# Performance work log

Hardware: AMD Instinct MI355X
Metric: run time of the kernel (lower is better)

Reference implementation:

```python
"""Hybrid decoder block (Griffin-style parallel gated branches).

One layer: pre-RMSNorm -> single combined input projection whose columns are
partitioned into (A) DSA-style sparse attention (token indexer + top-k gathered
keys, QK-norm, shared T5 relative-position bias), (B) chunked causal gMLP
spatial gating unit, and two per-channel sigmoid branch gates. Each branch is
projected to D_MODEL, merged by its gate, then one output projection and a
residual add; followed by pre-RMSNorm SwiGLU FFN with a residual add.

Input  x: (BATCH, SEQ, D_MODEL) float32
Output  : (BATCH, SEQ, D_MODEL)
"""
import math
import jax, jax.numpy as jnp
from jax import lax
import numpy as np

D_MODEL = 2048
BATCH = 4
SEQ = 2048
DEPTH = 1

N_HEADS_A = 8
HEAD_DIM_A = 128
WIDTH_A = N_HEADS_A * HEAD_DIM_A
N_IDX_HEADS = 16
IDX_DIM = 64
TOPK_MAX = 256
Q_BLOCK = 128
N_GROUPS_B = 8
GROUP_DIM_B = 128
WIDTH_B = N_GROUPS_B * GROUP_DIM_B
CHUNK = 128
D_FF = ((8 * D_MODEL + 3 * 256 - 1) // (3 * 256)) * 256
N_BUCKETS = 32
MAX_DISTANCE = 128
EPS = 1e-6
IN_SPLITS = (WIDTH_A, WIDTH_A, WIDTH_A, N_IDX_HEADS * IDX_DIM, IDX_DIM, N_IDX_HEADS,
             WIDTH_B, WIDTH_B, D_MODEL, D_MODEL)
D_IN = sum(IN_SPLITS)


def _rmsnorm(x, g):
    xf = x.astype(jnp.float32)
    y = xf * lax.rsqrt(jnp.mean(xf * xf, axis=-1, keepdims=True) + EPS)
    return (y * g.astype(jnp.float32)).astype(x.dtype)


def _t5_bucket(dist):
    max_exact = N_BUCKETS // 2
    d = jnp.maximum(dist.astype(jnp.float32), 1.0)
    large = max_exact + (jnp.log(d / max_exact) / math.log(MAX_DISTANCE / max_exact)
                         * (N_BUCKETS - max_exact)).astype(jnp.int32)
    large = jnp.minimum(large, N_BUCKETS - 1)
    return jnp.where(dist < max_exact, dist, large)


def _split_cols(proj):
    offs = np.cumsum(IN_SPLITS)[:-1].tolist()
    return jnp.split(proj, offs, axis=-1)


def _sparse_attention(q, k, v, q_idx, k_idx, w_idx, rel_bias):
    B, S = q.shape[0], q.shape[1]
    n_sel = min(TOPK_MAX, S // 4)
    n_blocks = S // Q_BLOCK
    scale = HEAD_DIM_A ** -0.5
    idx_scale = (IDX_DIM ** -0.5) * (N_IDX_HEADS ** -0.5)
    key_pos = jnp.arange(S, dtype=jnp.int32)
    b_ix = jnp.arange(B)[:, None, None]
    k_idx_f = k_idx.astype(jnp.float32)

    def block(i):
        t0 = i * Q_BLOCK
        qb = lax.dynamic_slice_in_dim(q, t0, Q_BLOCK, axis=1)
        qib = lax.dynamic_slice_in_dim(q_idx, t0, Q_BLOCK, axis=1).astype(jnp.float32)
        wib = lax.dynamic_slice_in_dim(w_idx, t0, Q_BLOCK, axis=1).astype(jnp.float32)
        q_pos = t0 + jnp.arange(Q_BLOCK, dtype=jnp.int32)
        head_scores = jax.nn.relu(jnp.einsum('bqhd,bsd->bqhs', qib, k_idx_f))
        score = jnp.einsum('bqhs,bqh->bqs', head_scores, wib) * idx_scale
        causal = key_pos[None, :] <= q_pos[:, None]
        score = jnp.where(causal[None], score, -jnp.inf)
        _, sel = lax.top_k(score, n_sel)
        k_sel = k[b_ix, sel]
        v_sel = v[b_ix, sel]
        dist = q_pos[None, :, None] - sel
        valid = dist >= 0
        bias = rel_bias[_t5_bucket(jnp.maximum(dist, 0))]
        logits = (jnp.einsum('bqhd,bqkhd->bhqk', qb, k_sel).astype(jnp.float32) * scale
                  + bias.astype(jnp.float32).transpose(0, 3, 1, 2))
        logits = jnp.where(valid[:, None], logits, -jnp.inf)
        p = jax.nn.softmax(logits, axis=-1).astype(v.dtype)
        return jnp.einsum('bhqk,bqkhd->bqhd', p, v_sel)

    out = lax.map(block, jnp.arange(n_blocks, dtype=jnp.int32))
    return out.transpose(1, 0, 2, 3, 4).reshape(B, S, WIDTH_A)


def _chunked_sgu(u, v, w_spatial, b_spatial, norm_g):
    B, S = u.shape[0], u.shape[1]
    v = _rmsnorm(v, norm_g)
    vc = v.reshape(B, S // CHUNK, CHUNK, N_GROUPS_B, GROUP_DIM_B)
    mask = jnp.tril(jnp.ones((CHUNK, CHUNK), dtype=bool))
    w = jnp.where(mask[None], w_spatial, 0.0)
    z = jnp.einsum('gts,bcsgd->bctgd', w, vc) + b_spatial.T[:, :, None]
    return u * z.reshape(B, S, WIDTH_B)


def setup_inputs(seed: int = 0) -> dict:
    key = jax.random.key(seed)
    ks = jax.random.split(key, 17)

    def nrm(k, shape, scale):
        return jax.random.normal(k, shape, jnp.float32) * scale

    return {
        "x": nrm(ks[0], (BATCH, SEQ, D_MODEL), 1.0),
        "norm1_g": 1.0 + nrm(ks[1], (DEPTH, D_MODEL), 0.02),
        "w_in": nrm(ks[2], (DEPTH, D_MODEL, D_IN), D_MODEL ** -0.5),
        "q_norm_g": 1.0 + nrm(ks[3], (DEPTH, HEAD_DIM_A), 0.02),
        "k_norm_g": 1.0 + nrm(ks[4], (DEPTH, HEAD_DIM_A), 0.02),
        "idx_k_norm_g": 1.0 + nrm(ks[5], (DEPTH, IDX_DIM), 0.02),
        "sgu_norm_g": 1.0 + nrm(ks[6], (DEPTH, WIDTH_B), 0.02),
        "w_spatial": nrm(ks[7], (DEPTH, N_GROUPS_B, CHUNK, CHUNK), 0.5 * CHUNK ** -0.5),
        "b_spatial": 1.0 + nrm(ks[8], (DEPTH, N_GROUPS_B, CHUNK), 0.1),
        "w_proj_a": nrm(ks[9], (DEPTH, WIDTH_A, D_MODEL), WIDTH_A ** -0.5),
        "w_proj_b": nrm(ks[10], (DEPTH, WIDTH_B, D_MODEL), WIDTH_B ** -0.5),
        "w_out": nrm(ks[11], (DEPTH, D_MODEL, D_MODEL), D_MODEL ** -0.5),
        "norm2_g": 1.0 + nrm(ks[12], (DEPTH, D_MODEL), 0.02),
        "w_ffn_gate": nrm(ks[13], (DEPTH, D_MODEL, D_FF), D_MODEL ** -0.5),
        "w_ffn_up": nrm(ks[14], (DEPTH, D_MODEL, D_FF), D_MODEL ** -0.5),
        "w_ffn_down": nrm(ks[15], (DEPTH, D_FF, D_MODEL), D_FF ** -0.5),
        "rel_bias": nrm(ks[16], (N_BUCKETS, N_HEADS_A), 0.5),
    }


def reference(x, norm1_g, w_in, q_norm_g, k_norm_g, idx_k_norm_g, sgu_norm_g,
              w_spatial, b_spatial, w_proj_a, w_proj_b, w_out, norm2_g,
              w_ffn_gate, w_ffn_up, w_ffn_down, rel_bias):
    B, S = x.shape[0], x.shape[1]
    for l in range(DEPTH):
        h = _rmsnorm(x, norm1_g[l])
        proj = h @ w_in[l]
        q, k, v, q_i, k_i, w_i, u_b, v_b, g_a, g_b = _split_cols(proj)
        q = _rmsnorm(q.reshape(B, S, N_HEADS_A, HEAD_DIM_A), q_norm_g[l])
        k = _rmsnorm(k.reshape(B, S, N_HEADS_A, HEAD_DIM_A), k_norm_g[l])
        v = v.reshape(B, S, N_HEADS_A, HEAD_DIM_A)
        q_i = q_i.reshape(B, S, N_IDX_HEADS, IDX_DIM)
        k_i = _rmsnorm(k_i, idx_k_norm_g[l])
        out_a = _sparse_attention(q, k, v, q_i, k_i, w_i, rel_bias)
        out_b = _chunked_sgu(jax.nn.gelu(u_b), jax.nn.gelu(v_b),
                             w_spatial[l], b_spatial[l], sgu_norm_g[l])
        merged = (jax.nn.sigmoid(g_a) * (out_a @ w_proj_a[l])
                  + jax.nn.sigmoid(g_b) * (out_b @ w_proj_b[l]))
        x = x + merged @ w_out[l]
        h = _rmsnorm(x, norm2_g[l])
        x = x + (jax.nn.silu(h @ w_ffn_gate[l]) * (h @ w_ffn_up[l])) @ w_ffn_down[l]
    return x
```

## Files before the change

kernel.hip:

```cpp
#include <hip/hip_runtime.h>
#include <hip/hip_cooperative_groups.h>
#include <cstdio>
#include <cstdint>
namespace cg = cooperative_groups;

#ifndef ONE_LAUNCH
#define ONE_LAUNCH 1
#endif
#ifndef REP_MASK
#define REP_MASK 0
#endif
#define NREP(k) (((REP_MASK >> (k)) & 1) ? 2 : 1)

#define LAS __attribute__((address_space(3)))
typedef unsigned short bf16;
typedef short bf16x8 __attribute__((ext_vector_type(8)));
typedef float f32x4 __attribute__((ext_vector_type(4)));
typedef float f32x16 __attribute__((ext_vector_type(16)));
typedef unsigned u32x4 __attribute__((ext_vector_type(4)));
typedef unsigned u32x2 __attribute__((ext_vector_type(2)));
typedef int i32x4 __attribute__((ext_vector_type(4)));
typedef int i32x8 __attribute__((ext_vector_type(8)));

constexpr int NB = 4, SEQ = 2048, DM = 2048, MTOK = NB * SEQ;
constexpr int WA = 1024, NH = 8, HD = 128, NIH = 16, IDXD = 64, WBW = 1024, NG = 8, CHUNK = 128;
constexpr int DFF = 5632, DIN = 10320, NIN = 10496;
constexpr float EPS = 1e-6f;
constexpr float LOG2E = 1.4426950408889634f;

constexpr size_t MiB = 1u << 20;
constexpr size_t WS_CTL = 0, CTL_BYTES = 144 * 1024;
constexpr size_t WS_KI = 1 * MiB;
constexpr size_t WS_WI = 2 * MiB;
constexpr size_t WS_WSP = 2 * MiB + 512 * 1024, WS_TBL = 2 * MiB + 768 * 1024;
constexpr size_t WS_MASK = 3 * MiB;
constexpr size_t WS_WIN = 5 * MiB;
constexpr size_t WS_MERGED = 5 * MiB;
constexpr size_t WS_SLAB = 5 * MiB;
constexpr size_t WS_WAB = 46 * MiB;
constexpr size_t WS_WOUT = 54 * MiB;
constexpr size_t WS_W1 = 62 * MiB;
constexpr size_t WS_W2 = 106 * MiB;
constexpr size_t WS_H1 = 128 * MiB;
constexpr size_t WS_OAB = 128 * MiB;
constexpr size_t WS_ACT = 128 * MiB;
constexpr size_t WS_Q = 160 * MiB, WS_K = 176 * MiB, WS_VT = 192 * MiB, WS_QI = 208 * MiB;
constexpr size_t WS_U = 224 * MiB, WS_VBT = 240 * MiB;
constexpr size_t WS_X1B = 224 * MiB;
constexpr size_t WS_GA = 256 * MiB, WS_GB = 288 * MiB;
constexpr size_t WS_END = 320 * MiB;
constexpr size_t OUT_H1F8 = 0, OUT_W8 = 16 * MiB;
constexpr size_t CTL_ROWSQ_VB = 0, CTL_ROWSQ2 = 32768, CTL_BAR = 65536, CTL_SEAM2 = 98304, CTL_PAIR = 131072;

constexpr int RING_BYTES = 131072, SCR_OFF = RING_BYTES, LDS_BYTES = 147456;

__device__ const unsigned char T5_BUCKET[128] = {0, 1, 2, 3, 4, 5, 6, 7, 8, 9, 10, 11, 12, 13, 14, 15, 16, 16, 16, 17, 17, 18, 18, 18, 19, 19, 19, 20, 20, 20, 20, 21, 21, 21, 21, 22, 22, 22, 22, 22, 23, 23, 23, 23, 23, 23, 24, 24, 24, 24, 24, 24, 25, 25, 25, 25, 25, 25, 25, 26, 26, 26, 26, 26, 26, 26, 26, 27, 27, 27, 27, 27, 27, 27, 27, 27, 27, 28, 28, 28, 28, 28, 28, 28, 28, 28, 28, 29, 29, 29, 29, 29, 29, 29, 29, 29, 29, 29, 29, 30, 30, 30, 30, 30, 30, 30, 30, 30, 30, 30, 30, 30, 30, 31, 31, 31, 31, 31, 31, 31, 31, 31, 31, 31, 31, 31, 31, 31};

__device__ __forceinline__ unsigned f2bf(float f) { unsigned u = __builtin_bit_cast(unsigned, f); return (u + 0x7fffu + ((u >> 16) & 1u)) >> 16; }
typedef float f32x2_t __attribute__((ext_vector_type(2))); typedef __bf16 bf16x2_t __attribute__((ext_vector_type(2)));
__device__ __forceinline__ unsigned pk2(float lo, float hi) { f32x2_t v = {lo, hi}; bf16x2_t b = __builtin_convertvector(v, bf16x2_t); return __builtin_bit_cast(unsigned, b); }
__device__ __forceinline__ float bf2f(unsigned v) { return __builtin_bit_cast(float, v << 16); }
__device__ __forceinline__ float sigmoidf_(float x) { return __builtin_amdgcn_rcpf(1.0f + __builtin_amdgcn_exp2f(-x * LOG2E)); }
__device__ __forceinline__ float gelu_tanh(float x) { const float t = x * (1.0f + 0.044715f * x * x) * (2.0f * 0.7978845608028654f); return x * sigmoidf_(t); }
__device__ __forceinline__ float wave_sum(float v) {
#pragma unroll
    for (int o = 1; o < 64; o <<= 1) v += __shfl_xor(v, o);
    return v;
}
__device__ __forceinline__ int rowoff16(int i) { return (i & 3) + 8 * (i >> 2); }
#define LDS_WAIT() asm volatile("s_waitcnt lgkmcnt(0)" ::: "memory")
#define LDS_BARRIER() do { asm volatile("s_waitcnt lgkmcnt(0)" ::: "memory"); __builtin_amdgcn_s_barrier(); asm volatile("" ::: "memory"); } while (0)
#define AT_WAIT_BARRIER() do { asm volatile("s_waitcnt vmcnt(0) lgkmcnt(0)" ::: "memory"); __builtin_amdgcn_s_barrier(); asm volatile("" ::: "memory"); } while (0)

namespace pg8 {
#define PG8_LAS __attribute__((address_space(3)))
typedef unsigned short bf16_t;
constexpr int BM = 256, BK = 64, HALF = 128, HTB = HALF * BK * 2, STAGE_BYTES = 8 * HTB, NXCD = 8, WGM = 8;
__host__ __device__ __forceinline__ int lds_byte(int r, int c) { const int st = (r >> 4) * 2 + (c >> 5), rr = r & 15, cc = c & 31, ob = rr * 64 + cc * 2; return st * 1024 + (ob ^ (((ob >> 9) & 1) << 5)); }
__host__ __device__ __forceinline__ void stage_rc(int b, int& R, int& C) { const int st = b / 1024, sb = b % 1024, swz = sb ^ (((sb >> 9) & 1) << 5); R = (st >> 1) * 16 + swz / 64; C = (st & 1) * 32 + (swz % 64) / 2; }
__host__ __device__ __forceinline__ int perm32(int rho) { const int n = rho >> 4, i = rho & 15; return 8 * (i >> 2) + 4 * n + (i & 3); }
struct Unit { int pm, pn; };
struct Gemm { const bf16_t* A; const bf16_t* Bt; int M, N, K, lda, ldb, T8 = 0; };
struct StaticOrder {
    int nM, nN, nwg, G, c;
    __host__ __device__ void init(int M, int N, int G_, int c_) { nM = M / BM; nN = N / BM; nwg = nM * nN; G = G_; c = c_; }
    __host__ __device__ bool next(int i, Unit& u) const {
        const long L = (long)i * G + c; if (L >= nwg) return false;
        int wgid = (int)L; { const int q = nwg / NXCD, r = nwg % NXCD, xcd = wgid % NXCD, off = wgid / NXCD; wgid = (xcd < r ? xcd * (q + 1) : r * (q + 1) + (xcd - r) * q) + off; }
        const int nig = WGM * nN, gid = wgid / nig, fm = gid * WGM, gsz = (nM - fm) < WGM ? (nM - fm) : WGM;
        u.pm = fm + ((wgid % nig) % gsz); u.pn = (wgid % nig) / gsz; return true;
    }
};
typedef f32x4 Acc[2][2][4][2];

template <bool F8> struct Frag;
template <> struct Frag<false> { bf16x8 k[2]; };
template <> struct Frag<true>  { i32x8 v; };
__device__ __forceinline__ void frag_ld(Frag<false>& d, const PG8_LAS unsigned char* p) { d.k[0] = *(const PG8_LAS bf16x8*)p; d.k[1] = *(const PG8_LAS bf16x8*)(p + 1024); }
__device__ __forceinline__ void frag_ld(Frag<true>& d, const PG8_LAS unsigned char* p) { d.v.lo = *(const PG8_LAS i32x4*)p; d.v.hi = *(const PG8_LAS i32x4*)(p + 1024); }
template <bool ASM> __device__ __forceinline__ void frag_mma(f32x4& c, const Frag<false>& b, const Frag<false>& a) {
    if constexpr (ASM) { asm volatile("v_mfma_f32_16x16x32_bf16 %0, %1, %2, %0" : "+v"(c) : "v"(b.k[0]), "v"(a.k[0])); asm volatile("v_mfma_f32_16x16x32_bf16 %0, %1, %2, %0" : "+v"(c) : "v"(b.k[1]), "v"(a.k[1])); }
    else { c = __builtin_amdgcn_mfma_f32_16x16x32_bf16(b.k[0], a.k[0], c, 0, 0, 0); c = __builtin_amdgcn_mfma_f32_16x16x32_bf16(b.k[1], a.k[1], c, 0, 0, 0); }
}
template <bool ASM> __device__ __forceinline__ void frag_mma(f32x4& c, const Frag<true>& b, const Frag<true>& a) { asm volatile("v_mfma_f32_16x16x128_f8f6f4 %0, %1, %2, %0" : "+v"(c) : "v"(b.v), "v"(a.v)); }
struct NoMid { static constexpr bool ACTIVE = false; __device__ __forceinline__ void operator()(Acc&, const Unit&, int, int, int, int) const {} };
struct OneUnit { int pm, pn; __device__ __forceinline__ bool next(int i, Unit& u) const { if (i != 0) return false; u.pm = pm; u.pn = pn; return true; } };
template <class Epi, class Mid = NoMid, int EREP = 1, class Sched = StaticOrder, int MODE = 0>
__device__ __forceinline__ void gemm_phase(PG8_LAS unsigned char* lds, const Gemm g, const Sched& S, const Epi& E, const Mid& H = Mid()) {
    int tid_ = threadIdx.x; asm volatile("" : "+v"(tid_));
    const int tid = tid_, wid = __builtin_amdgcn_readfirstlane(tid >> 6), lane = tid & 63, wr = wid >> 2, wc = wid & 3, fr = lane & 15, fq = lane >> 4;
    constexpr bool FP8 = MODE != 0;
    const int K = g.K, nt = K / BK, T8 = MODE == 2 ? g.T8 : 0, th = MODE == 2 ? T8 : (nt >> 1);
    unsigned voffA[2], voffB[2];
#pragma unroll
    for (int i = 0; i < 2; ++i) { int R, C; stage_rc(tid * 16 + i * 8192, R, C); const int Rb = Epi::PERM ? ((R & ~31) + perm32(R & 31)) : R; voffA[i] = (unsigned)(R * g.lda + C) * 2u; voffB[i] = (unsigned)(Rb * g.ldb + C) * 2u; }
    const size_t kstep = (size_t)(BK * 2);
    const size_t hstepA = (size_t)HALF * g.lda * 2, hstepB = (size_t)HALF * g.ldb * 2;
    const size_t tstepA = 2 * hstepA, tstepB = 2 * hstepB;
    const unsigned ldsw = (unsigned)wid * 1024u;
    const int aoff = lds_byte(wr * 64 + fr, fq * 8), boff = lds_byte(wc * 32 + fr, fq * 8);
#define PG8_SA(b, h) (((b) * 2 + (h)) * HTB)
#define PG8_SB(b, h) ((4 + (b) * 2 + (h)) * HTB)
#define PG8_STAGE(bufoff, gbase, voff) do { _Pragma("unroll") for (int _i = 0; _i < 2; ++_i) \
        __builtin_amdgcn_global_load_lds((const unsigned*)((const char*)(gbase) + (voff)[_i]), (PG8_LAS unsigned*)(lds + (bufoff) + ldsw + _i * 8192), 16, 0, 0); } while (0)
#define PG8_LDF(dst, i, base) frag_ld(dst[i], lds + (base) + (i) * 2048)
#define PG8_LDA(dst, b, h) do { _Pragma("unroll") for (int m = 0; m < 4; ++m) PG8_LDF(dst, m, PG8_SA(b, h) + aoff); } while (0)
#define PG8_LDB(dst, b, h) do { _Pragma("unroll") for (int n = 0; n < 2; ++n) PG8_LDF(dst, n, PG8_SB(b, h) + boff); } while (0)
#define PG8_MMA(ai, bj, At, Bt) do { __builtin_amdgcn_s_setprio(1); _Pragma("unroll") for (int m = 0; m < 4; ++m) _Pragma("unroll") for (int n = 0; n < 2; ++n) frag_mma<MODE == 2>(acc[ai][bj][m][n], Bt[n], At[m]); \
        __builtin_amdgcn_s_setprio(0); } while (0)
#define PG8_WAIT_V(n) asm volatile("s_waitcnt vmcnt(" #n ")" ::: "memory")
#define PG8_WAIT_L(n) asm volatile("s_waitcnt lgkmcnt(" #n ")" ::: "memory")
#define PG8_BAR __builtin_amdgcn_s_barrier()
#define PG8_SCHED __builtin_amdgcn_sched_barrier(0)
    Unit cur, nxt; int ui = 0;
    if (!S.next(0, cur)) return;
// ... 394 lines not shown
    for (int kc = 0; kc < 16; ++kc) {
        LAS unsigned char* cur = lds + (kc & 3) * 32768;
        if (kc + 3 < 16) kiwi_issue(H1r, Wr, kc + 3, lds + ((kc + 3) & 3) * 32768, wave, lane);
        const bf16x8 a = *(const LAS bf16x8*)(cur + fbase);
#pragma unroll
        for (int cb = 0; cb < 3; ++cb) { const bf16x8 bfr = *(const LAS bf16x8*)(cur + (32 + 32 * cb) * 256 + fbase); acc[cb] = __builtin_amdgcn_mfma_f32_32x32x16_bf16(a, bfr, acc[cb], 0, 0, 0); }
        if (kc + 3 < 16) asm volatile("s_waitcnt vmcnt(8)" ::: "memory"); else if (kc + 2 < 16) asm volatile("s_waitcnt vmcnt(4)" ::: "memory"); else asm volatile("s_waitcnt vmcnt(0)" ::: "memory");
        LDS_BARRIER();
    }
    LAS float* part = (LAS float*)lds;
#pragma unroll
    for (int cb = 0; cb < 3; ++cb)
#pragma unroll
        for (int i = 0; i < 16; ++i) part[(wave * 48 + cb * 16 + i) * 64 + lane] = acc[cb][i];
    LDS_BARRIER();
#pragma unroll
    for (int ii = 0; ii < 2; ++ii) {
        const int i = 2 * wave + ii; float v[3];
#pragma unroll
        for (int cb = 0; cb < 3; ++cb) { float s = 0.f;
#pragma unroll
            for (int w = 0; w < 8; ++w) s += part[(w * 48 + cb * 16 + i) * 64 + lane];
            v[cb] = s; }
        float ss = v[0] * v[0] + v[1] * v[1];
        ss += __shfl_xor(ss, 1); ss += __shfl_xor(ss, 2); ss += __shfl_xor(ss, 4); ss += __shfl_xor(ss, 8); ss += __shfl_xor(ss, 16);
        const float rs = 1.0f / sqrtf(ss * (1.0f / 64.0f) + EPS);
        const size_t row = (size_t)(rb * 32 + rowoff16(i) + 4 * hs);
        KI[row * 64 + r] = (bf16)f2bf(v[0] * rs * gki[r]); KI[row * 64 + 32 + r] = (bf16)f2bf(v[1] * rs * gki[32 + r]);
        if (r < 16) WI[row * 16 + r] = v[2];
    }
    LDS_BARRIER();
}

constexpr int W8_FLAG = 0x10000;
__device__ __forceinline__ int rowmap(int mode, int n) {
    if (mode == 1) {
        if (n < 2048) return FP8_QK ? (W8_FLAG | (6144 + n)) : n;
        if (n < 3072) return W8_FLAG | (4096 + (n - 2048));
        if (n < 4096) return (FP8_QK ? 0 : 2048) + (n - 3072);
        if (n < 4160) return 10240 + (n - 4096); if (n < 4176) return 10240 + 64 + (n - 4160);
        if (n < 5200) return (FP8_QK ? 1024 : 3072) + (n - 4176);
        if (n < 6224) return W8_FLAG | (5120 + (n - 5200));
        const int j = n - 6224, gb = j >> 11, c = j & 2047; return W8_FLAG | ((c >> 7) * 256 + gb * 128 + (c & 127)); }
    if (mode == 4) return W8_FLAG | n;
    if (mode == 2) return (n >> 7) * 256 + (n & 127);
    if (mode == 3) return (n >> 7) * 256 + 128 + (n & 127);
    return n;
}
constexpr int P0_PITCH = 68, P0_WAVE_BYTES = 64 * P0_PITCH * 4;
__device__ __forceinline__ void p0_transpose_item(const float* W, int N, bf16* WT, int ldk, int koff, int mode, const float* kscale, LAS float* scr, int item, int lane, unsigned char* W8 = nullptr, int pitch8 = 2048) {
    const int nblk = (N + 63) / 64, kb = item / nblk, nb = item % nblk, k0 = 64 * kb, n0 = 64 * nb;
    const int kr = lane >> 4, nc = lane & 15; const bool ok = (n0 + 4 * nc) < N;
    const float* wp = W + (size_t)(k0 + kr) * N + n0 + 4 * nc;
    f32x4 v[16];
#pragma unroll
    for (int i = 0; i < 16; ++i) v[i] = ok ? __builtin_nontemporal_load((const f32x4*)(wp + (size_t)(4 * i) * N)) : (f32x4){0.f, 0.f, 0.f, 0.f};
#pragma unroll
    for (int i = 0; i < 16; ++i) *(LAS f32x4*)(scr + (4 * i + kr) * P0_PITCH + 4 * nc) = v[i];
    LDS_WAIT(); asm volatile("" ::: "memory");
    const int c = lane & 7, ng = lane >> 3;
    f32x4 ks0 = (f32x4){1.f, 1.f, 1.f, 1.f}, ks1 = ks0;
    if (kscale) { ks0 = *(const f32x4*)(kscale + k0 + 8 * c); ks1 = *(const f32x4*)(kscale + k0 + 8 * c + 4); }
#pragma unroll
    for (int j = 0; j < 2; ++j) {
        const int nn = 4 * (ng + 8 * j);
        f32x4 r[8];
#pragma unroll
        for (int kk = 0; kk < 8; ++kk) r[kk] = *(const LAS f32x4*)(scr + (8 * c + kk) * P0_PITCH + nn) * (kk < 4 ? ks0[kk] : ks1[kk - 4]);
        const int rm = (n0 + nn < N) ? rowmap(mode, n0 + nn) : 0;
        if (((mode == 1 || mode == 4) && (rm & W8_FLAG)) || (mode == 5 && k0 < FFN_KF)) {
            {
                unsigned char* op8 = W8 + (size_t)(rm & (W8_FLAG - 1)) * pitch8 + k0 + 8 * c;
#pragma unroll
                for (int e = 0; e < 4; ++e) { u32x2 o; o.x = pk4_fp8(r[0][e] * GATE_WSCALE, r[1][e] * GATE_WSCALE, r[2][e] * GATE_WSCALE, r[3][e] * GATE_WSCALE); o.y = pk4_fp8(r[4][e] * GATE_WSCALE, r[5][e] * GATE_WSCALE, r[6][e] * GATE_WSCALE, r[7][e] * GATE_WSCALE); __builtin_nontemporal_store(o, (u32x2*)(op8 + (size_t)e * pitch8)); }
            }
        } else if (n0 + nn < N) {
            bf16* op = WT + (size_t)rm * ldk + koff + k0 + 8 * c;
#pragma unroll
            for (int e = 0; e < 4; ++e) { u32x4 o; o.x = pk2(r[0][e], r[1][e]); o.y = pk2(r[2][e], r[3][e]); o.z = pk2(r[4][e], r[5][e]); o.w = pk2(r[6][e], r[7][e]); __builtin_nontemporal_store(o, (u32x4*)(op + (size_t)e * ldk)); }
        }
    }
    LDS_WAIT(); asm volatile("" ::: "memory");
}
__device__ __forceinline__ void p0_prologue(const Ptrs& P, LAS unsigned char* lds, int vcu, int G) {
    const int tid = threadIdx.x, lane = tid & 63, wave = __builtin_amdgcn_readfirstlane(tid >> 6);
    unsigned char* ws = P.ws;
    LAS float* scr = (LAS float*)(lds + wave * P0_WAVE_BYTES);
    const int gw = vcu * 8 + wave, NGW = G * 8;
    bf16* WIN = (bf16*)(ws + WS_WIN); bf16* WAB = (bf16*)(ws + WS_WAB); bf16* WOUT = (bf16*)(ws + WS_WOUT); bf16* W1 = (bf16*)(ws + WS_W1); bf16* W2 = (bf16*)(ws + WS_W2);
    unsigned char* H1F8 = (unsigned char*)P.out + OUT_H1F8; unsigned char* W8 = (unsigned char*)P.out + OUT_W8;
    constexpr int I_IN = 32 * 162, I_A = 16 * 32, I_O = 32 * 32, I_G = 32 * 88, I_D = 88 * 32;
    constexpr int NITEMS = I_IN + 2 * I_A + I_O + 2 * I_G + I_D;
    for (int it = gw; it < NITEMS; it += NGW) {
        int r = it;
        if (r < I_IN) { p0_transpose_item(P.w_in, DIN, WIN, 2048, 0, 1, nullptr, scr, r, lane, W8); continue; } r -= I_IN;
        if (r < I_A) { p0_transpose_item(P.w_proj_a, 2048, WAB, 2048, 0, 4, nullptr, scr, r, lane, (unsigned char*)WAB, 4096); continue; } r -= I_A;
        if (r < I_A) { p0_transpose_item(P.w_proj_b, 2048, WAB, 2048, 1024, 0, nullptr, scr, r, lane); continue; } r -= I_A;
        if (r < I_O) { p0_transpose_item(P.w_out, 2048, WOUT, 2048, 0, 0, nullptr, scr, r, lane); continue; } r -= I_O;
        if (r < I_G) { p0_transpose_item(P.w_gate, DFF, W1, 2048, 0, 2, P.norm2_g, scr, r, lane); continue; } r -= I_G;
        if (r < I_G) { p0_transpose_item(P.w_up, DFF, W1, 2048, 0, 3, P.norm2_g, scr, r, lane); continue; } r -= I_G;
        p0_transpose_item(P.w_down, 2048, W2, DFF, 0, 5, nullptr, scr, r, lane, (unsigned char*)W2, DFF * 2);
    }
    for (int rr = DIN + gw; rr < NIN; rr += NGW) { u32x4* p = (u32x4*)(WIN + (size_t)rr * 2048); for (int j = lane; j < 256; j += 64) p[j] = (u32x4){0u, 0u, 0u, 0u}; }
    bf16* H1 = (bf16*)(ws + WS_H1);
    for (int m = gw; m < MTOK; m += NGW) {
        const f32x4* xr = (const f32x4*)(P.x + (size_t)m * DM) + lane; const f32x4* gr = (const f32x4*)P.norm1_g + lane;
        f32x4 v[8]; float s = 0.f;
#pragma unroll
        for (int j = 0; j < 8; ++j) { v[j] = __builtin_nontemporal_load(xr + 64 * j); s += (v[j][0] * v[j][0] + v[j][1] * v[j][1]) + (v[j][2] * v[j][2] + v[j][3] * v[j][3]); }
        const float rs = 1.0f / sqrtf(wave_sum(s) * (1.0f / DM) + EPS);
        u32x2* o = (u32x2*)(H1 + (size_t)m * DM) + lane; unsigned* o8 = (unsigned*)(H1F8 + (size_t)m * DM) + lane;
#pragma unroll
        for (int j = 0; j < 8; ++j) { const f32x4 gg = gr[64 * j]; const float h0 = v[j][0] * rs * gg[0], h1 = v[j][1] * rs * gg[1], h2 = v[j][2] * rs * gg[2], h3 = v[j][3] * rs * gg[3];
            u32x2 w; w.x = pk2(h0, h1); w.y = pk2(h2, h3); __builtin_nontemporal_store(w, o + 64 * j); __builtin_nontemporal_store(pk4_fp8(h0, h1, h2, h3), o8 + 64 * j); }
    }
    const int gt = vcu * 512 + tid, NGT = G * 512;
    bf16* WSP = (bf16*)(ws + WS_WSP); float* TBL = (float*)(ws + WS_TBL);
    for (int i = gt; i < NG * CHUNK * CHUNK; i += NGT) { const int s = i & 127, t = (i >> 7) & 127; WSP[i] = (bf16)f2bf(s <= t ? P.w_spatial[i] : 0.f); }
    for (int i = gt; i < NH * 132; i += NGT) { const int h = i / 132, d = i % 132; const int bk = d < 128 ? (int)T5_BUCKET[d] : 31; TBL[i] = P.rel_bias[bk * NH + h] * LOG2E; }
}

constexpr int IDX_ROW = 2048, IDX_WAVE_BYTES = 2 * IDX_ROW * 4;
__device__ __forceinline__ float half_min(float v) { v = fminf(v, __shfl_xor(v, 1)); v = fminf(v, __shfl_xor(v, 2)); v = fminf(v, __shfl_xor(v, 4)); v = fminf(v, __shfl_xor(v, 8)); return fminf(v, __shfl_xor(v, 16)); }
__device__ __forceinline__ float half_max(float v) { v = fmaxf(v, __shfl_xor(v, 1)); v = fmaxf(v, __shfl_xor(v, 2)); v = fmaxf(v, __shfl_xor(v, 4)); v = fmaxf(v, __shfl_xor(v, 8)); return fmaxf(v, __shfl_xor(v, 16)); }
__device__ __forceinline__ void indexer_unit(int b, int tb, const bf16* QI, const bf16* KI, const float* WI, unsigned* MASK, LAS unsigned char* lds, int wave, int lane, int mode = 0) {
    const int r = lane & 31, hs = lane >> 5;
    const int qa = tb * 16 + 2 * wave;
    const int cmax = (qa + 1) >> 5;
    const int aq = qa + ((r >> 2) & 1), ah = (r & 3) + 4 * (r >> 3);
    const bf16* ap = QI + ((size_t)(b * SEQ + aq)) * 1024 + ah * 64 + 8 * hs;
    bf16x8 af[4];
#pragma unroll
    for (int kk = 0; kk < 4; ++kk) af[kk] = *(const bf16x8*)(ap + 16 * kk);
    const int myq = qa + hs;
    const f32x4* wp = (const f32x4*)(WI + (size_t)(b * SEQ + myq) * 16);
    float wg[16];
#pragma unroll
    for (int j = 0; j < 4; ++j) { const f32x4 t = wp[j]; wg[4 * j] = t[0]; wg[4 * j + 1] = t[1]; wg[4 * j + 2] = t[2]; wg[4 * j + 3] = t[3]; }
    const bf16* kib = KI + (size_t)(b * SEQ) * 64;
    const unsigned kio = (unsigned)((8 * wave + (lane >> 3)) * 64 + (((lane & 7) ^ (((8 * wave + (lane >> 3)) >> 1) & 7)) * 8)) * 2u;
#define IDX_ISSUE(ch, buf) do { _Pragma("unroll") for (int _j = 0; _j < 4; ++_j) \
        __builtin_amdgcn_global_load_lds((const unsigned*)((const char*)kib + (size_t)(ch) * 32768 + (size_t)_j * 8192 + kio), (LAS unsigned*)((buf) + (wave + 8 * _j) * 1024), 16, 0, 0); } while (0)
    const unsigned fb = (unsigned)(r * 128 + ((((r >> 1) & 7) ^ hs) << 4));
    float u[64];
    float mn4[4] = {INFINITY, INFINITY, INFINITY, INFINITY}, mx4[4] = {-INFINITY, -INFINITY, -INFINITY, -INFINITY};
    if (mode != 2) {
        IDX_ISSUE(0, lds);
        if (8 <= cmax) { IDX_ISSUE(1, lds + 32768); asm volatile("s_waitcnt vmcnt(4)" ::: "memory"); } else asm volatile("s_waitcnt vmcnt(0)" ::: "memory");
        LDS_BARRIER();
    }
#pragma unroll
    for (int ch = 0; ch < 8; ++ch) {
        if (8 * ch <= cmax && mode != 2) {
            LAS unsigned char* cur = lds + (ch % 3) * 32768;
            const bool ahead = (ch + 2 < 8) && (8 * (ch + 2) <= cmax);
            if (ahead) IDX_ISSUE(ch + 2, lds + ((ch + 2) % 3) * 32768);
#pragma unroll
            for (int j = 0; j < 8; ++j) {
                const int c = 8 * ch + j;
                {
                    f32x16 acc;
#pragma unroll
                    for (int i = 0; i < 16; ++i) acc[i] = 0.f;
#pragma unroll
                    for (int kk = 0; kk < 4; ++kk) { const bf16x8 kf = *(const LAS bf16x8*)(cur + j * 4096 + (fb ^ (unsigned)(kk << 5))); acc = __builtin_amdgcn_mfma_f32_32x32x16_bf16(af[kk], kf, acc, 0, 0, 0); }
                    float s4[4] = {0.f, 0.f, 0.f, 0.f};
#pragma unroll
                    for (int i = 0; i < 16; ++i) { const float av = acc[i]; const int rb = __float_as_int(av); s4[i & 3] += wg[i] * __int_as_float(rb > 0 ? rb : 0); }
                    const float sv = (s4[0] + s4[1]) + (s4[2] + s4[3]); const bool ok = (32 * c + r <= myq);
                    u[c] = ok ? sv : -INFINITY; mx4[j & 3] = fmaxf(mx4[j & 3], ok ? sv : -INFINITY); mn4[j & 3] = fminf(mn4[j & 3], ok ? sv : INFINITY);
                }
            }
            if (ahead) asm volatile("s_waitcnt vmcnt(4)" ::: "memory"); else asm volatile("s_waitcnt vmcnt(0)" ::: "memory");
            LDS_BARRIER();
        } else {
#pragma unroll
            for (int j = 0; j < 8; ++j) u[8 * ch + j] = -INFINITY;
        }
    }
#undef IDX_ISSUE
    if (mode == 1) return;
    float T = -3.0e38f;
    if (qa >= 256) {
        float L = half_min(fminf(fminf(mn4[0], mn4[1]), fminf(mn4[2], mn4[3]))), H = half_max(fmaxf(fmaxf(mx4[0], mx4[1]), fmaxf(mx4[2], mx4[3])));
        bool done0 = false, done1 = false;
// ... 275 lines not shown
    return b;
}
__device__ __forceinline__ void xcd_barrier_complete(unsigned* bar, unsigned x, unsigned& nloc, unsigned& nx) {
    const unsigned G = gridDim.x * gridDim.y * gridDim.z;
    unsigned sum, cnt, mine, sp = 0u;
    for (;;) {
        sum = 0u; cnt = 0u; mine = 0u;
#pragma unroll
        for (unsigned j = 0; j < 16; ++j) { const unsigned c = xb_ld(&bar[XB_XCNT(j)]); sum += c; cnt += (c > 0u) ? 1u : 0u; mine = (j == x) ? c : mine; }
        if (sum == G) break;
        __builtin_amdgcn_s_sleep(1);
        if ((++sp & 255u) == 0u) { if (xb_ld(&bar[XB_TMO])) break; if (sp > XB_SPIN_CAP) { atomicAdd(&bar[XB_TMO], 1u); break; } }
    }
    nloc = mine > 0u ? mine : 1u; nx = cnt > 0u ? cnt : 1u;
}
__device__ __forceinline__ void xcd_barrier(const XcdBarrier& b) {
    asm volatile("s_waitcnt vmcnt(0)" ::: "memory");
    __syncthreads();
    if (threadIdx.x == 0) {
        unsigned* bar = b.bar;
        __builtin_amdgcn_s_waitcnt(0);
        unsigned nloc = b.st[0], nx = b.st[1];
        if (nloc == 0u) { xcd_barrier_complete(bar, b.x, nloc, nx); b.st[0] = nloc; b.st[1] = nx; }
        const unsigned old = xb_add(&bar[XB_XSUB(b.x)], 1u);
        const unsigned gen = old / nloc;
        if (old + 1u == (gen + 1u) * nloc) {
            __builtin_amdgcn_fence(__ATOMIC_RELEASE, "agent");
            asm volatile("s_waitcnt vmcnt(0)" ::: "memory");
            const unsigned og = xb_add(&bar[XB_TOP], 1u);
            const unsigned tg = og / nx;
            if (og + 1u == (tg + 1u) * nx) xb_add(&bar[XB_TOPGEN], 1u);
            else XB_SPIN(xb_ld(&bar[XB_TOPGEN]) == tg, bar);
            __builtin_amdgcn_fence(__ATOMIC_ACQUIRE, "agent");
            xb_add(&bar[XB_XGEN(b.x)], 1u);
            asm volatile("s_waitcnt vmcnt(0)" ::: "memory");
        } else {
            XB_SPIN(xb_ld(&bar[XB_XGEN(b.x)]) == gen, bar);
            __builtin_amdgcn_fence(__ATOMIC_ACQUIRE, "agent");
            asm volatile("s_waitcnt vmcnt(0)" ::: "memory");
        }
    }
    __syncthreads();
}

struct Args { Ptrs p; int ph_lo, ph_hi, vbrep, mode; };
constexpr int NPHASE = 8;

__global__ void __launch_bounds__(512, 2) fwd(Args args) {
    extern __shared__ __attribute__((aligned(16))) unsigned char lds_raw[];
    LAS unsigned char* lds = (LAS unsigned char*)lds_raw;
    const Ptrs& P = args.p; unsigned char* ws = P.ws;
    const int tid = threadIdx.x, lane = tid & 63, wave = __builtin_amdgcn_readfirstlane(tid >> 6);
    const int G = gridDim.x, bx = blockIdx.x;
    const int vcu = (G % 8 == 0) ? (bx % 8) * (G / 8) + bx / 8 : bx;
    const int lo = args.ph_lo, hi = args.ph_hi;
#ifndef PHASE_MASK
#define PHASE_MASK 0xff
#endif
#define IN(k) (((PHASE_MASK >> (k)) & 1) && lo <= (k) && (k) < hi)
#if ONE_LAUNCH
    volatile LAS unsigned* bst = (volatile LAS unsigned*)(lds + LDS_BYTES - 64);
    if (tid < 16) bst[tid] = 0u;
    {
        unsigned* ctl = (unsigned*)(ws + WS_CTL);
        for (int i = bx * 512 + tid; i < (int)(CTL_BYTES / 4); i += G * 512) __hip_atomic_store(&ctl[i], 0u, __ATOMIC_RELAXED, __HIP_MEMORY_SCOPE_AGENT);
        asm volatile("s_waitcnt vmcnt(0)" ::: "memory");
    }
    __syncthreads();
    if (tid == 0) __builtin_amdgcn_fence(__ATOMIC_RELEASE, "agent");
    cg::this_grid().sync();
    XcdBarrier xbar = xcd_barrier_post((unsigned*)(ws + WS_CTL + CTL_BAR), bst);
#define SEAM(k) do { if (IN(k) && IN((k) + 1)) { xcd_barrier(xbar); if (NREP(13) == 2) xcd_barrier(xbar); } } while (0)
#else
#define SEAM(k) do { } while (0)
#endif
    bf16* WIN = (bf16*)(ws + WS_WIN); bf16* WAB = (bf16*)(ws + WS_WAB); bf16* WOUT = (bf16*)(ws + WS_WOUT); bf16* W1 = (bf16*)(ws + WS_W1); bf16* W2 = (bf16*)(ws + WS_W2);
    bf16* H1 = (bf16*)(ws + WS_H1); bf16* OAB = (bf16*)(ws + WS_OAB); bf16* ACT = (bf16*)(ws + WS_ACT);
    bf16* Qb = (bf16*)(ws + WS_Q); bf16* Kb = (bf16*)(ws + WS_K); bf16* VT = (bf16*)(ws + WS_VT); bf16* QI = (bf16*)(ws + WS_QI);
    bf16* Ub = (bf16*)(ws + WS_U); bf16* VBT = (bf16*)(ws + WS_VBT); bf16* X1B = (bf16*)(ws + WS_X1B); const unsigned char* GA = ws + WS_GA; const unsigned char* GB = ws + WS_GB;
    bf16* KI = (bf16*)(ws + WS_KI); float* WI = (float*)(ws + WS_WI); bf16* WSP = (bf16*)(ws + WS_WSP); float* TBL = (float*)(ws + WS_TBL);
    unsigned* MASK = (unsigned*)(ws + WS_MASK); bf16* MERGED = (bf16*)(ws + WS_MERGED);
    float* rowsq_vb = (float*)(ws + WS_CTL + CTL_ROWSQ_VB); float* rowsq2 = (float*)(ws + WS_CTL + CTL_ROWSQ2);

    if (IN(0)) for (int rep = 0; rep < NREP(0); ++rep) { p0_prologue(P, lds, vcu, G); }
    SEAM(0);
    if (IN(1)) for (int rep = 0; rep < NREP(1); ++rep) {
        { pg8::Gemm g{H1, WIN, MTOK, P1_NB16, DM, DM, DM}; pg8::StaticOrder S; S.init(MTOK, P1_NB16, G, bx);
          EpiIn<false> E{ws, P.q_norm_g, P.k_norm_g};
          pg8::gemm_phase<EpiIn<false>, pg8::NoMid, NREP(12)>(lds, g, S, E); }
        { pg8::Gemm g{(const pg8::bf16_t*)((const unsigned char*)P.out + OUT_H1F8), (const pg8::bf16_t*)((const unsigned char*)P.out + OUT_W8), MTOK, P1_NF8, DM / 2, DM / 2, DM / 2}; pg8::StaticOrder S; S.init(MTOK, P1_NF8, G, bx);
          EpiIn<true> E{ws, P.q_norm_g, P.k_norm_g};
          pg8::gemm_phase<EpiIn<true>, pg8::NoMid, 1, pg8::StaticOrder, true>(lds, g, S, E); }
        for (int rb = bx; rb < MTOK / 32; rb += G) kiwi_unit(rb, H1, WIN, P.idx_k_norm_g, KI, WI, lds, wave, lane);
    }
    SEAM(1);
    if (IN(2)) for (int rep = 0; rep < NREP(2); ++rep) {
        for (int r2 = 0; r2 < NREP(8); ++r2)
        for (int p = vcu; p < 256; p += G) { const int b = p >> 6, i = p & 63; indexer_unit(b, i, QI, KI, WI, MASK, lds, wave, lane, args.mode); indexer_unit(b, 127 - i, QI, KI, WI, MASK, lds, wave, lane, args.mode); }
#if ONE_LAUNCH
        asm volatile("s_waitcnt vmcnt(0)" ::: "memory");
        __syncthreads();
        if (IN(3) && tid == 0) { __builtin_amdgcn_fence(__ATOMIC_RELEASE, "agent"); asm volatile("s_waitcnt vmcnt(0)" ::: "memory"); (void)xb_add((unsigned*)(ws + WS_CTL + CTL_SEAM2), 1u); }
#else
        __syncthreads();
#endif
        if (args.mode == 0)
        for (int r2 = 0; r2 < NREP(9); ++r2)
        for (int un = vcu; un < 512; un += G) { const int b = un >> 7, c = (un >> 3) & 15, g = un & 7; sgu_unit(b, c, g, WSP, VBT, Ub, rowsq_vb, 1.0f / (float)(WBW * NREP(1) * NREP(12) * args.vbrep), P.sgu_norm_g, P.b_spatial, OAB, (LAS float*)(lds + SCR_OFF), wave, lane); }
    }
#if ONE_LAUNCH
    if (IN(2) && IN(3)) {
        __syncthreads();
        if (tid == 0) { unsigned* c2 = (unsigned*)(ws + WS_CTL + CTL_SEAM2); XB_SPIN(xb_ld(c2) < (unsigned)G, xbar.bar); __builtin_amdgcn_fence(__ATOMIC_ACQUIRE, "agent"); asm volatile("s_waitcnt vmcnt(0)" ::: "memory"); }
        __syncthreads();
    }
#endif
    if (IN(3)) for (int rep = 0; rep < NREP(3); ++rep) {
        LAS float* tbl = (LAS float*)(lds + SCR_OFF);
        for (int p = vcu; p < 256; p += G) {
            const int b = p >> 6, h = (p >> 3) & 7, i = p & 7;
            __syncthreads();
            if (tid < 132) tbl[tid] = TBL[h * 132 + tid];
            __syncthreads();
            bf16x8 qfx[8]; u32x2 mwx;
            attn_unit(b, h, i, Qb, Kb, VT, MASK, tbl, OAB, lds, wave, lane, 0, false, true, qfx, mwx, 15 - i);
            attn_unit(b, h, 15 - i, Qb, Kb, VT, MASK, tbl, OAB, lds, wave, lane, (i + 1) & 1, true, false, qfx, mwx, 0);
        }
    }
    SEAM(3);
    if (IN(4)) for (int rep = 0; rep < NREP(4); ++rep) {
        pg8::Gemm g{OAB, WAB, MTOK, DM, 1536, DM, DM, 8}; pg8::StaticOrder S; S.init(MTOK, DM, G, bx);
        EpiMerge E{GB, MERGED}; MidMerge H{GA, GB, 1.0f / (GATE_WSCALE * OA_SCALE)}; pg8::gemm_phase<EpiMerge, MidMerge, 1, pg8::StaticOrder, 2>(lds, g, S, E, H);
    }
    SEAM(4);
    if (IN(5)) for (int rep = 0; rep < NREP(5); ++rep) {
        pg8::Gemm g{MERGED, WOUT, MTOK, DM, DM, DM, DM}; pg8::StaticOrder S; S.init(MTOK, DM, G, bx);
        EpiOut E{P.x, X1B, rowsq2}; pg8::gemm_phase(lds, g, S, E);
    }
    SEAM(5);
    if (IN(6)) for (int rep = 0; rep < NREP(6); ++rep) {
        { pg8::Gemm g{X1B, W1, MTOK, 10240, DM, DM, DM}; pg8::StaticOrder S; S.init(MTOK, 10240, G, bx); EpiFfnUp E{rowsq2, ACT, 0}; pg8::gemm_phase(lds, g, S, E); }
        if (G == 256) {
            const int xcd = bx & 7, idx = bx >> 3, t = xcd * 16 + (idx >> 1), half = idx & 1;
            pg8::Gemm g{X1B + half * 1024, W1 + (size_t)10240 * 2048 + half * 1024, MTOK, 1024, 1024, DM, DM}; pg8::OneUnit S{t >> 2, t & 3};
            EpiFfnUpPair E{rowsq2, ACT, 40, half, (float*)(ws + WS_SLAB) + (size_t)t * 65536, (unsigned*)(ws + WS_CTL + CTL_PAIR) + t * 16};
            pg8::gemm_phase<EpiFfnUpPair, pg8::NoMid, 1, pg8::OneUnit>(lds, g, S, E);
        } else {
            pg8::Gemm g{X1B, W1 + (size_t)10240 * 2048, MTOK, 1024, DM, DM, DM}; pg8::StaticOrder S; S.init(MTOK, 1024, G, bx); EpiFfnUp E{rowsq2, ACT, 40}; pg8::gemm_phase(lds, g, S, E);
        }
    }
    SEAM(6);
    if (IN(7)) for (int rep = 0; rep < NREP(7); ++rep) {
        pg8::Gemm g{ACT, W2, MTOK, DM, FFN_T8 * 64 + (DFF - FFN_KF), DFF, DFF, FFN_T8}; pg8::StaticOrder S; S.init(MTOK, DM, G, bx);
        EpiFfnDown E{X1B, P.out}; MidScale H{1.0f / GATE_WSCALE}; pg8::gemm_phase<EpiFfnDown, MidScale, 1, pg8::StaticOrder, 2>(lds, g, S, E, H);
    }
#undef IN
#undef SEAM
}

extern "C" void kernel_launch(void* const* d_in, const int* in_sizes, int n_in, void* d_out, int out_size, void* d_ws, size_t ws_size, hipStream_t stream) {
    static int grid = 0;
    if (grid == 0) {
        if (n_in != 17 || in_sizes[0] != MTOK * DM || out_size != MTOK * DM || ws_size < WS_END) { fprintf(stderr, "kernel_launch: unexpected shapes (n_in %d, in0 %d, out %d, ws %zu < %zu); nothing launched\n", n_in, n_in > 0 ? in_sizes[0] : -1, out_size, ws_size, (size_t)WS_END); grid = -1; return; }
        int dev = 0, cus = 0;
        if (hipGetDevice(&dev) != hipSuccess || hipDeviceGetAttribute(&cus, hipDeviceAttributeMultiprocessorCount, dev) != hipSuccess) { grid = -1; return; }
        if (hipFuncSetAttribute((const void*)fwd, hipFuncAttributeMaxDynamicSharedMemorySize, LDS_BYTES) != hipSuccess) { fprintf(stderr, "kernel_launch: hipFuncSetAttribute failed\n"); grid = -1; return; }
        int per_cu = 0;
        if (hipOccupancyMaxActiveBlocksPerMultiprocessor(&per_cu, (const void*)fwd, 512, LDS_BYTES) != hipSuccess || per_cu < 1) { fprintf(stderr, "kernel_launch: occupancy query says %d blocks per CU\n", per_cu); (void)hipGetLastError(); grid = -1; return; }
// ... 28 lines not shown
```

Baseline: 974.2 us.

## Split prologue barrier so input-GEMM dependencies signal before remaining weight transposes

The prologue is split into two parts. Part one covers the w_in transpose, padding zeroing, the first RMSNorm and the tables, and then posts a per-block arrival counter. Part two handles the transposes of the later-phase weights. Each block then waits only until every block has posted, which replaces the full grid barrier at seam 0 and lets the tail of part two overlap barrier skew. The change relies on the new counter being reset between launches and on later seams covering the part-two weights.

```diff
diff --git a/kernel.hip b/kernel.hip
--- a/kernel.hip
+++ b/kernel.hip
@@ -50,7 +50,7 @@
 constexpr size_t WS_GA = 256 * MiB, WS_GB = 288 * MiB;
 constexpr size_t WS_END = 320 * MiB;
 constexpr size_t OUT_H1F8 = 0, OUT_W8 = 16 * MiB;
-constexpr size_t CTL_ROWSQ_VB = 0, CTL_ROWSQ2 = 32768, CTL_BAR = 65536, CTL_SEAM2 = 98304, CTL_PAIR = 131072;
+constexpr size_t CTL_ROWSQ_VB = 0, CTL_ROWSQ2 = 32768, CTL_BAR = 65536, CTL_SEAM2 = 98304, CTL_SEAM0 = 98368, CTL_PAIR = 131072;
 
 constexpr int RING_BYTES = 131072, SCR_OFF = RING_BYTES, LDS_BYTES = 147456;
 
@@ -611,7 +611,7 @@
     }
     LDS_WAIT(); asm volatile("" ::: "memory");
 }
-__device__ __forceinline__ void p0_prologue(const Ptrs& P, LAS unsigned char* lds, int vcu, int G) {
+__device__ __forceinline__ void p0_prologue(const Ptrs& P, LAS unsigned char* lds, int vcu, int G, int part) {
     const int tid = threadIdx.x, lane = tid & 63, wave = __builtin_amdgcn_readfirstlane(tid >> 6);
     unsigned char* ws = P.ws;
     LAS float* scr = (LAS float*)(lds + wave * P0_WAVE_BYTES);
@@ -620,7 +620,9 @@
     unsigned char* H1F8 = (unsigned char*)P.out + OUT_H1F8; unsigned char* W8 = (unsigned char*)P.out + OUT_W8;
     constexpr int I_IN = 32 * 162, I_A = 16 * 32, I_O = 32 * 32, I_G = 32 * 88, I_D = 88 * 32;
     constexpr int NITEMS = I_IN + 2 * I_A + I_O + 2 * I_G + I_D;
-    for (int it = gw; it < NITEMS; it += NGW) {
+    const int it_hi = (part == 1) ? I_IN : NITEMS;
+    int it0 = gw; if (part == 2 && gw < I_IN) it0 = gw + ((I_IN - gw + NGW - 1) / NGW) * NGW;
+    for (int it = it0; it < it_hi; it += NGW) {
         int r = it;
         if (r < I_IN) { p0_transpose_item(P.w_in, DIN, WIN, 2048, 0, 1, nullptr, scr, r, lane, W8); continue; } r -= I_IN;
         if (r < I_A) { p0_transpose_item(P.w_proj_a, 2048, WAB, 2048, 0, 4, nullptr, scr, r, lane, (unsigned char*)WAB, 4096); continue; } r -= I_A;
@@ -630,6 +632,7 @@
         if (r < I_G) { p0_transpose_item(P.w_up, DFF, W1, 2048, 0, 3, P.norm2_g, scr, r, lane); continue; } r -= I_G;
         p0_transpose_item(P.w_down, 2048, W2, DFF, 0, 5, nullptr, scr, r, lane, (unsigned char*)W2, DFF * 2);
     }
+    if (part == 2) return;
     for (int rr = DIN + gw; rr < NIN; rr += NGW) { u32x4* p = (u32x4*)(WIN + (size_t)rr * 2048); for (int j = lane; j < 256; j += 64) p[j] = (u32x4){0u, 0u, 0u, 0u}; }
     bf16* H1 = (bf16*)(ws + WS_H1);
     for (int m = gw; m < MTOK; m += NGW) {
@@ -1071,8 +1074,25 @@
     unsigned* MASK = (unsigned*)(ws + WS_MASK); bf16* MERGED = (bf16*)(ws + WS_MERGED);
     float* rowsq_vb = (float*)(ws + WS_CTL + CTL_ROWSQ_VB); float* rowsq2 = (float*)(ws + WS_CTL + CTL_ROWSQ2);
 
-    if (IN(0)) for (int rep = 0; rep < NREP(0); ++rep) { p0_prologue(P, lds, vcu, G); }
-    SEAM(0);
+    if (IN(0)) for (int rep = 0; rep < NREP(0); ++rep) {
+#if ONE_LAUNCH
+        p0_prologue(P, lds, vcu, G, 1);
+        asm volatile("s_waitcnt vmcnt(0)" ::: "memory");
+        __syncthreads();
+        if (IN(1) && tid == 0) { __builtin_amdgcn_fence(__ATOMIC_RELEASE, "agent"); asm volatile("s_waitcnt vmcnt(0)" ::: "memory"); (void)xb_add((unsigned*)(ws + WS_CTL + CTL_SEAM0), 1u); }
+        p0_prologue(P, lds, vcu, G, 2);
+#else
+        p0_prologue(P, lds, vcu, G, 0);
+#endif
+    }
+#if ONE_LAUNCH
+    if (IN(0) && IN(1)) {
+        asm volatile("s_waitcnt vmcnt(0)" ::: "memory");
+        __syncthreads();
+        if (tid == 0) { unsigned* c0 = (unsigned*)(ws + WS_CTL + CTL_SEAM0); XB_SPIN(xb_ld(c0) < (unsigned)G, xbar.bar); __builtin_amdgcn_fence(__ATOMIC_ACQUIRE, "agent"); asm volatile("s_waitcnt vmcnt(0)" ::: "memory"); }
+        __syncthreads();
+    }
+#endif
     if (IN(1)) for (int rep = 0; rep < NREP(1); ++rep) {
         { pg8::Gemm g{H1, WIN, MTOK, P1_NB16, DM, DM, DM}; pg8::StaticOrder S; S.init(MTOK, P1_NB16, G, bx);
           EpiIn<false> E{ws, P.q_norm_g, P.k_norm_g};
```

Measured after the change: 968.0 us, median of 3. Within noise of the previous version (-0.6%).
